# Kernel optimization log

Hardware: AMD Instinct MI355X
Metric: run time of the kernel (lower is better)

The kernel has to match this reference:

```python
"""Hybrid decoder trunk: DEPTH layers, each = [pre-RMSNorm -> one combined input projection ->
parallel causal token mixers (mLSTM matrix memory | multi-scale causal pooling | differential
attention with QK-norm + rotary) -> per-branch projection to D_MODEL -> per-channel sigmoid-gated
sum -> one output projection -> residual] then [pre-RMSNorm -> SwiGLU FFN -> residual].

Input  x: (BATCH, SEQ, D_MODEL) float32.
Output   : (BATCH, SEQ, D_MODEL) residual stream after DEPTH layers.
"""
import math
import jax, jax.numpy as jnp
from jax import lax
import numpy as np

D_MODEL = 1024
BATCH = 8
SEQ = 4096
DEPTH = 2

M_HEADS = 4
M_DH = D_MODEL // M_HEADS
M_W = M_HEADS * M_DH
M_CHUNK = 128
CONV_W = 4
POOL_WINDOWS = (2, 4, 8, 16)
POOL_GROUPS = 4
POOL_W = D_MODEL
POOL_G = POOL_W // POOL_GROUPS
A_HEADS = 8
A_DK = 64
A_DV = 2 * A_DK
A_QK_W = A_HEADS * 2 * A_DK
A_V_W = A_HEADS * A_DV
Q_BLOCK = 128
ROPE_THETA = 10000.0
N_BRANCH = 3
FF = -(-8 * D_MODEL // (3 * 256)) * 256
NORM_EPS = 1e-6
NEG_BIG = -1e30

SPLIT_SIZES = (M_W, M_W, M_W, M_W, M_HEADS, M_HEADS, POOL_W, A_QK_W, A_QK_W, A_V_W, N_BRANCH * D_MODEL)
N_IN = sum(SPLIT_SIZES)


def rmsnorm(x, g):
    xf = x.astype(jnp.float32)
    y = xf * lax.rsqrt(jnp.mean(xf * xf, axis=-1, keepdims=True) + NORM_EPS)
    return (y * g.astype(jnp.float32)).astype(x.dtype)


def rope(x):
    S, d = x.shape[-2], x.shape[-1]
    half = d // 2
    inv = ROPE_THETA ** (-jnp.arange(half, dtype=jnp.float32) / half)
    ang = jnp.arange(S, dtype=jnp.float32)[:, None] * inv[None, :]
    cos, sin = jnp.cos(ang), jnp.sin(ang)
    xf = x.astype(jnp.float32)
    x1, x2 = xf[..., :half], xf[..., half:]
    return jnp.concatenate([x1 * cos - x2 * sin, x2 * cos + x1 * sin], axis=-1).astype(x.dtype)


def causal_conv(u, w):
    C = u.shape[-1]
    return lax.conv_general_dilated(u, w[:, None, :].astype(u.dtype), window_strides=(1,),
                                    padding=((CONV_W - 1, 0),),
                                    dimension_numbers=('NWC', 'WIO', 'NWC'),
                                    feature_group_count=C)


def mlstm_chunkwise(q, k, v, i_pre, f_pre):
    """Stabilised mLSTM in chunkwise-parallel form.
    q,k,v: (B,H,S,Dh) f32; i_pre,f_pre: (B,H,S) f32. Returns (C_t q_t)/max(|n_t.q_t|,1) as (B,H,S,Dh)."""
    B, H, S, Dh = q.shape
    L = M_CHUNK
    NC = S // L
    q = q.reshape(B, H, NC, L, Dh) * (Dh ** -0.5)
    k = k.reshape(B, H, NC, L, Dh)
    v = v.reshape(B, H, NC, L, Dh)
    li = i_pre.reshape(B, H, NC, L)
    lf = jax.nn.log_sigmoid(f_pre).reshape(B, H, NC, L)
    b = jnp.cumsum(lf, axis=-1)
    g = b[..., -1]
    w_state = g[..., None] - b + li
    m_loc = jnp.max(w_state, axis=-1)
    e_state = jnp.exp(w_state - m_loc[..., None])
    C_loc = jnp.einsum('bhcsk,bhcsv->bhckv', k * e_state[..., None], v)
    n_loc = jnp.einsum('bhcs,bhcsk->bhck', e_state, k)

    def step(carry, inp):
        C, n, m = carry
        g_c, m_c, C_c, n_c = inp
        m_new = jnp.maximum(g_c + m, m_c)
        a = jnp.exp(g_c + m - m_new)
        bb = jnp.exp(m_c - m_new)
        C_new = a[..., None, None] * C + bb[..., None, None] * C_c
        n_new = a[..., None] * n + bb[..., None] * n_c
        return (C_new, n_new, m_new), (C, n, m)

    init = (jnp.zeros((B, H, Dh, Dh), jnp.float32), jnp.zeros((B, H, Dh), jnp.float32),
            jnp.full((B, H), NEG_BIG, jnp.float32))
    xs = (jnp.moveaxis(g, 2, 0), jnp.moveaxis(m_loc, 2, 0), jnp.moveaxis(C_loc, 2, 0), jnp.moveaxis(n_loc, 2, 0))
    _, (C_prev, n_prev, m_prev) = lax.scan(step, init, xs)
    C_prev = jnp.moveaxis(C_prev, 0, 2)
    n_prev = jnp.moveaxis(n_prev, 0, 2)
    m_prev = jnp.moveaxis(m_prev, 0, 2)

    causal = jnp.tril(jnp.ones((L, L), dtype=bool))
    Dm = jnp.where(causal, b[..., :, None] - b[..., None, :] + li[..., None, :], -jnp.inf)
    m_inter = b + m_prev[..., None]
    m_t = jnp.maximum(m_inter, jnp.max(Dm, axis=-1))
    P = jnp.exp(Dm - m_t[..., None])
    Sqk = jnp.einsum('bhcjd,bhcsd->bhcjs', q, k) * P
    inter = jnp.exp(m_inter - m_t)
    num = jnp.einsum('bhcjs,bhcsv->bhcjv', Sqk, v) + inter[..., None] * jnp.einsum('bhcjk,bhckv->bhcjv', q, C_prev)
    den = jnp.sum(Sqk, axis=-1) + inter * jnp.einsum('bhcjk,bhck->bhcj', q, n_prev)
    h = num / jnp.maximum(jnp.abs(den), jnp.exp(-m_t))[..., None]
    return h.reshape(B, H, S, Dh)


def pool_mixer(u, w_pool, scale):
    B, S, _ = u.shape
    uf = u.astype(jnp.float32)
    cs = jnp.concatenate([jnp.zeros((B, 1, POOL_W), jnp.float32), jnp.cumsum(uf, axis=1)], axis=1)
    pos1 = jnp.arange(1, S + 1)
    means = []
    for gi, w in enumerate(POOL_WINDOWS):
        c = cs[..., gi * POOL_G:(gi + 1) * POOL_G]
        lo = jnp.concatenate([jnp.zeros((B, w - 1, POOL_G), jnp.float32), c[:, :S - w + 1]], axis=1)
        cnt = jnp.minimum(pos1, w).astype(jnp.float32)
        means.append((c[:, 1:] - lo) / cnt[None, :, None])
    pooled = jnp.concatenate(means, axis=-1) - uf
    y = jnp.einsum('bsgi,gio->bsgo', pooled.reshape(B, S, POOL_GROUPS, POOL_G),
                   w_pool.astype(jnp.float32)).reshape(B, S, POOL_W)
    return (y * scale.astype(jnp.float32)).astype(u.dtype)


def diff_attention(q, k, v, lam):
    B, H, _, S, dk = q.shape
    nb = S // Q_BLOCK
    qb = jnp.moveaxis(q.reshape(B, H, 2, nb, Q_BLOCK, dk), 3, 0)
    kpos = jnp.arange(S)
    scale = dk ** -0.5

    def block(args):
        q_blk, blk = args
        s = jnp.einsum('bhcqd,bhckd->bhcqk', q_blk, k).astype(jnp.float32) * scale
        qpos = blk * Q_BLOCK + jnp.arange(Q_BLOCK)
        s = jnp.where(kpos[None, :] <= qpos[:, None], s, -jnp.inf)
        p = jax.nn.softmax(s, axis=-1)
        a = p[:, :, 0] - lam * p[:, :, 1]
        return jnp.einsum('bhqk,bhkd->bhqd', a, v.astype(jnp.float32))

    out = lax.map(block, (qb, jnp.arange(nb)))
    return jnp.moveaxis(out, 0, 2).reshape(B, H, S, v.shape[-1]).astype(v.dtype)


def hybrid_mixer(x, layer_idx, g_mix, w_in, b_if, conv_qk, w_m_out, w_pool, pool_scale,
                 g_qk, lam_p, g_diff_head, w_diff_out, w_out):
    B, S, _ = x.shape
    h = rmsnorm(x, g_mix)
    proj = h @ w_in
    mq, mk, mv, mo, mi, mf, pu, aq, ak, av, gate_pre = jnp.split(
        proj, np.cumsum(SPLIT_SIZES)[:-1].tolist(), axis=-1)

    qk = jax.nn.silu(causal_conv(jnp.concatenate([mq, mk], axis=-1), conv_qk))
    mq, mk = jnp.split(qk, 2, axis=-1)

    def heads(t):
        return t.reshape(B, S, M_HEADS, M_DH).transpose(0, 2, 1, 3).astype(jnp.float32)

    i_pre = (mi + b_if[:M_HEADS]).astype(jnp.float32).transpose(0, 2, 1)
    f_pre = (mf + b_if[M_HEADS:]).astype(jnp.float32).transpose(0, 2, 1)
    hm = mlstm_chunkwise(heads(mq), heads(mk), heads(mv), i_pre, f_pre)
    hm = hm.transpose(0, 2, 1, 3).reshape(B, S, M_W).astype(x.dtype)
    y_m = (jax.nn.sigmoid(mo) * hm) @ w_m_out

    y_p = pool_mixer(pu, w_pool, pool_scale)

    q = aq.reshape(B, S, A_HEADS, 2, A_DK).transpose(0, 2, 3, 1, 4)
    k = ak.reshape(B, S, A_HEADS, 2, A_DK).transpose(0, 2, 3, 1, 4)
    q = rope(rmsnorm(q, g_qk[0]))
    k = rope(rmsnorm(k, g_qk[1]))
    v = av.reshape(B, S, A_HEADS, A_DV).transpose(0, 2, 1, 3)
    lam_init = 0.8 - 0.6 * math.exp(-0.3 * layer_idx)
    lp = lam_p.astype(jnp.float32)
    lam = jnp.exp(jnp.sum(lp[0] * lp[1])) - jnp.exp(jnp.sum(lp[2] * lp[3])) + lam_init
    o = diff_attention(q, k, v, lam)
    o = rmsnorm(o, g_diff_head) * (1.0 - lam_init)
    y_a = o.transpose(0, 2, 1, 3).reshape(B, S, A_V_W) @ w_diff_out

    g_m, g_p, g_a = jnp.split(jax.nn.sigmoid(gate_pre), N_BRANCH, axis=-1)
    merged = g_m * y_m + g_p * y_p + g_a * y_a
    return merged @ w_out


def swiglu_ffn(x, g_ffn, w_gate_up, w_down):
    h = rmsnorm(x, g_ffn)
    gate, up = jnp.split(h @ w_gate_up, 2, axis=-1)
    return (jax.nn.silu(gate) * up) @ w_down


def setup_inputs(seed: int = 0) -> dict:
    key = jax.random.key(seed)
    ks = jax.random.split(key, 18)
    f32 = jnp.float32

    def nrm(k, shape, scale):
        return jax.random.normal(k, shape, f32) * scale

    x = nrm(ks[0], (BATCH, SEQ, D_MODEL), 1.0)
    g_mix = 1.0 + nrm(ks[1], (DEPTH, D_MODEL), 0.02)
    w_in = nrm(ks[2], (DEPTH, D_MODEL, N_IN), D_MODEL ** -0.5)
    b_i = nrm(ks[3], (DEPTH, M_HEADS), 0.1)
    b_f = jnp.linspace(3.0, 6.0, M_HEADS, dtype=f32)[None, :] + nrm(ks[4], (DEPTH, M_HEADS), 0.1)
    b_if = jnp.concatenate([b_i, b_f], axis=-1)
    conv_qk = nrm(ks[5], (DEPTH, CONV_W, 2 * M_W), CONV_W ** -0.5)
    w_m_out = nrm(ks[6], (DEPTH, M_W, D_MODEL), M_W ** -0.5)
    w_pool = nrm(ks[7], (DEPTH, POOL_GROUPS, POOL_G, POOL_G), POOL_G ** -0.5)
    pool_scale = 1.0 + nrm(ks[8], (DEPTH, POOL_W), 0.02)
    g_qk = 1.0 + nrm(ks[9], (DEPTH, 2, A_DK), 0.02)
    lam_p = nrm(ks[10], (DEPTH, 4, A_DK), 0.1)
    g_diff_head = 1.0 + nrm(ks[11], (DEPTH, A_DV), 0.02)
    w_diff_out = nrm(ks[12], (DEPTH, A_V_W, D_MODEL), A_V_W ** -0.5)
    w_out = nrm(ks[13], (DEPTH, D_MODEL, D_MODEL), D_MODEL ** -0.5)
    g_ffn = 1.0 + nrm(ks[14], (DEPTH, D_MODEL), 0.02)
    w_gate_up = nrm(ks[15], (DEPTH, D_MODEL, 2 * FF), D_MODEL ** -0.5)
    w_down = nrm(ks[16], (DEPTH, FF, D_MODEL), FF ** -0.5)
    return {"x": x, "g_mix": g_mix, "w_in": w_in, "b_if": b_if, "conv_qk": conv_qk,
            "w_m_out": w_m_out, "w_pool": w_pool, "pool_scale": pool_scale, "g_qk": g_qk,
            "lam_p": lam_p, "g_diff_head": g_diff_head, "w_diff_out": w_diff_out, "w_out": w_out,
            "g_ffn": g_ffn, "w_gate_up": w_gate_up, "w_down": w_down}


def reference(x, g_mix, w_in, b_if, conv_qk, w_m_out, w_pool, pool_scale, g_qk, lam_p,
              g_diff_head, w_diff_out, w_out, g_ffn, w_gate_up, w_down):
    for l in range(DEPTH):
        x = x + hybrid_mixer(x, l, g_mix[l], w_in[l], b_if[l], conv_qk[l], w_m_out[l], w_pool[l],
                             pool_scale[l], g_qk[l], lam_p[l], g_diff_head[l], w_diff_out[l], w_out[l])
        x = x + swiglu_ffn(x, g_ffn[l], w_gate_up[l], w_down[l])
    return x
```

## Files before the change

kernel.hip:

```cpp
#include <hip/hip_runtime.h>
#include <hip/hip_cooperative_groups.h>
#include <cstdio>
#include <cstdint>
namespace cg = cooperative_groups;
namespace pg8 {
#define PG8_LAS __attribute__((address_space(3)))
typedef unsigned short bf16_t;
typedef short bf16x8 __attribute__((ext_vector_type(8)));
typedef float f32x4 __attribute__((ext_vector_type(4)));
typedef unsigned u32x4 __attribute__((ext_vector_type(4)));
constexpr int BM = 256, BK = 64, HALF = 128, HTB = HALF * BK * 2  , STAGE_BYTES = 8 * HTB, NXCD = 8, WGM = 8;

__host__ __device__ __forceinline__ int lds_byte(int r, int c) { const int st = (r >> 4) * 2 + (c >> 5), rr = r & 15, cc = c & 31, ob = rr * 64 + cc * 2; return st * 1024 + (ob ^ (((ob >> 9) & 1) << 5)); }
__host__ __device__ __forceinline__ void stage_rc(int b, int& R, int& C) { const int st = b / 1024, sb = b % 1024, swz = sb ^ (((sb >> 9) & 1) << 5); R = (st >> 1) * 16 + swz / 64; C = (st & 1) * 32 + (swz % 64) / 2; }
__host__ __device__ __forceinline__ int perm32(int rho) { const int n = rho >> 4, i = rho & 15; return 8 * (i >> 2) + 4 * n + (i & 3); }

struct Unit { int pm, pn; };
struct Gemm { const bf16_t* A; const bf16_t* Bt; int M, N, K, lda, a_pn_off; };

struct StaticOrder {
    int nM, nN, nwg, G, c;
    __host__ __device__ void init(int M, int N, int G_, int c_) { nM = M / BM; nN = N / BM; nwg = nM * nN; G = G_; c = c_; }
    __host__ __device__ bool next(int i, Unit& u) const {
        const long L = (long)i * G + c; if (L >= nwg) return false;
// ... 361 lines not shown
#pragma unroll
    for (int j = 0; j < 4; ++j) { const int n = (lane >> 3) + 8 * j; const LAS float* s = scr + (8 * c) * 33 + n;
        const float sc = rowscale ? rowscale[n] : 1.0f;
        u32x4 o; o.x = cvt_pk_bf16(s[0 * 33] * sc, s[1 * 33] * sc); o.y = cvt_pk_bf16(s[2 * 33] * sc, s[3 * 33] * sc); o.z = cvt_pk_bf16(s[4 * 33] * sc, s[5 * 33] * sc); o.w = cvt_pk_bf16(s[6 * 33] * sc, s[7 * 33] * sc);
        *(u32x4*)(WT + (size_t)(dstrow0 + n) * K + k0 + 8 * c) = o; }
    LDS_WAIT();
}
__device__ __forceinline__ void phase_weights(const Args& a, int l, LAS unsigned char* lds) {
    const int tid = my_tid(), lane = tid & 63, wave = tid >> 6;
    LAS float* scr = (LAS float*)(lds + wave * 8704);
    const int gw = blockIdx.x * 8 + wave, NGW = gridDim.x * 8;
    unsigned char* ws = a.ws;
    const float* w_in = a.in[2] + (size_t)l * DM * NIN;
    const float* w_mo = a.in[5] + (size_t)l * DM * DM;
    const float* w_pool = a.in[6] + (size_t)l * 4 * 256 * 256;
    const float* pscale = a.in[7] + (size_t)l * DM;
    const float* w_diff = a.in[11] + (size_t)l * DM * DM;
    const float* w_out = a.in[12] + (size_t)l * DM * DM;
    const float* w_gu = a.in[14] + (size_t)l * DM * 2 * FF;
    const float* w_dn = a.in[15] + (size_t)l * FF * DM;
    constexpr int I0 = 16 * (NP / 32), I1 = 16 * 32, I2 = 4 * 4 * 8, I3 = I1, I4 = I1, I5 = 16 * (2 * FF / 32), I6 = (FF / 64) * 32;
    constexpr int NIT = I0 + I1 + I2 + I3 + I4 + I5 + I6;
    for (int it = gw; it < NIT; it += NGW) {
        int r = it;
        if (r < I0) { const int nb = r % (NP / 32), kb = r / (NP / 32), n0 = nb * 32; cvt_item(w_in, NIN, kb * 64, n0 < 4096 ? n0 : n0 + 8, (bf16_t*)(ws + WS_WIN), DM, n0, nullptr, scr, lane); continue; } r -= I0;
        if (r < I1) { const int nb = r % 32, kb = r / 32; cvt_item(w_mo, DM, kb * 64, nb * 32, (bf16_t*)(ws + WS_WMO), DM, nb * 32, nullptr, scr, lane); continue; } r -= I1;
        if (r < I2) { const int g = r / 32, q = r % 32, nb = q % 8, kb = q / 8; cvt_item(w_pool + g * 65536, 256, kb * 64, nb * 32, (bf16_t*)(ws + WS_WPOOL), 256, g * 256 + nb * 32, pscale + g * 256 + nb * 32, scr, lane); continue; } r -= I2;
        if (r < I3) { const int nb = r % 32, kb = r / 32; cvt_item(w_diff, DM, kb * 64, nb * 32, (bf16_t*)(ws + WS_WDIFF), DM, nb * 32, nullptr, scr, lane); continue; } r -= I3;
        if (r < I4) { const int nb = r % 32, kb = r / 32; cvt_item(w_out, DM, kb * 64, nb * 32, (bf16_t*)(ws + WS_WOUT), DM, nb * 32, nullptr, scr, lane); continue; } r -= I4;
        if (r < I5) { const int nb = r % (2 * FF / 32), kb = r / (2 * FF / 32), n0 = nb * 32, pn = n0 >> 8, wi = n0 & 255;
            const int sc0 = wi < 128 ? 128 * pn + wi : FF + 128 * pn + (wi - 128);
            cvt_item(w_gu, 2 * FF, kb * 64, sc0, (bf16_t*)(ws + WS_WGU), DM, n0, nullptr, scr, lane); continue; } r -= I5;
        { const int nb = r % 32, kb = r / 32; cvt_item(w_dn, DM, kb * 64, nb * 32, (bf16_t*)(ws + WS_WDN), FF, nb * 32, nullptr, scr, lane); }
    }
    if (l == 0) {
        float2* tab = (float2*)(ws + WS_ROPE);
        for (int e = blockIdx.x * NTHR + tid; e < SEQ * 32; e += gridDim.x * NTHR) {
            const int pos = e >> 5, i = e & 31;
            double inv = 1.0; const double rr = 0.74989420933245582730;
            for (int j = 0; j < i; ++j) inv *= rr;
            const double t2 = inv * inv; double cs = 1.0, sn = inv, tc = 1.0, tsn = inv;
#pragma unroll
            for (int n = 1; n <= 12; ++n) { tc *= -t2 / (double)((2 * n - 1) * (2 * n)); cs += tc; tsn *= -t2 / (double)((2 * n) * (2 * n + 1)); sn += tsn; }
            double zr = 1.0, zi = 0.0, br = cs, bi = sn;
            for (int b = 0; b < 12; ++b) { if ((pos >> b) & 1) { const double nr = zr * br - zi * bi, ni = zr * bi + zi * br; zr = nr; zi = ni; } const double sr = br * br - bi * bi, si = 2.0 * br * bi; br = sr; bi = si; }
            tab[e] = make_float2((float)zr, (float)zi);
        }
    }
}

template <bool GATES>
__device__ __forceinline__ void phase_norm(const float* x, const float* gain, bf16_t* hn, int nrows, const float* w_in_l, const float* bif, float* gif, LAS unsigned char* lds) {
    const int tid = my_tid(), lane = tid & 63, wave = tid >> 6;
    LAS float* wif = (LAS float*)lds;
    f32x4 wr[GATES ? 8 : 1][4];
    if (GATES) {
        for (int i = 0; i < 16; ++i) { const int idx = tid + NTHR * i, k = idx >> 3, e = idx & 7; wif[e * 1024 + k] = w_in_l[(size_t)k * NIN + 4096 + e]; }
        __syncthreads();
#pragma unroll
        for (int e = 0; e < 8; ++e)
#pragma unroll
            for (int j = 0; j < 4; ++j) wr[e][j] = *(const LAS f32x4*)(wif + e * 1024 + 4 * lane + 256 * j);
    }
    const int gw = blockIdx.x * 8 + wave, NGW = gridDim.x * 8;
    f32x4 gv[4];
#pragma unroll
    for (int j = 0; j < 4; ++j) gv[j] = *(const f32x4*)(gain + 4 * lane + 256 * j);
    f32x4 v[4], nx[4];
    if (gw < nrows) { const f32x4* xr = (const f32x4*)(x + (size_t)gw * DM) + lane;
#pragma unroll
        for (int j = 0; j < 4; ++j) nx[j] = xr[64 * j]; }
    for (int row = gw; row < nrows; row += NGW) {
        float ss = 0.f;
#pragma unroll
        for (int j = 0; j < 4; ++j) v[j] = nx[j];
        if (row + NGW < nrows) { const f32x4* xr = (const f32x4*)(x + (size_t)(row + NGW) * DM) + lane;
#pragma unroll
            for (int j = 0; j < 4; ++j) nx[j] = xr[64 * j]; }
#pragma unroll
        for (int j = 0; j < 4; ++j) ss += (v[j].x * v[j].x + v[j].y * v[j].y) + (v[j].z * v[j].z + v[j].w * v[j].w);
        const float rstd = 1.0f / sqrtf(wave_sum(ss) * (1.0f / DM) + 1e-6f);
        u32x2* o8 = (u32x2*)(hn + (size_t)row * DM) + lane;
#pragma unroll
        for (int j = 0; j < 4; ++j) { v[j] = v[j] * rstd * gv[j]; u32x2 w; w.x = cvt_pk_bf16(v[j].x, v[j].y); w.y = cvt_pk_bf16(v[j].z, v[j].w); o8[64 * j] = w; }
        if (GATES) {
            float ga[8];
#pragma unroll
            for (int e = 0; e < 8; ++e) { float s = 0.f;
#pragma unroll
                for (int j = 0; j < 4; ++j) { const f32x4 w = wr[e][j]; s += (v[j].x * w.x + v[j].y * w.y) + (v[j].z * w.z + v[j].w * w.w); }
                ga[e] = s; }
            float h4[4], h2[2], h1;
            { const bool up = (lane & 32) != 0;
#pragma unroll
              for (int i = 0; i < 4; ++i) { const float mine = up ? ga[4 + i] : ga[i], other = up ? ga[i] : ga[4 + i]; h4[i] = mine + __shfl_xor(other, 32); } }
            { const bool up = (lane & 16) != 0;
#pragma unroll
              for (int i = 0; i < 2; ++i) { const float mine = up ? h4[2 + i] : h4[i], other = up ? h4[i] : h4[2 + i]; h2[i] = mine + __shfl_xor(other, 16); } }
            { const bool up = (lane & 8) != 0; const float mine = up ? h2[1] : h2[0], other = up ? h2[0] : h2[1]; h1 = mine + __shfl_xor(other, 8); }
            h1 += __shfl_xor(h1, 4); h1 += __shfl_xor(h1, 2); h1 += __shfl_xor(h1, 1);
            if ((lane & 7) == 0) {
                const int e = 4 * (lane >> 5) + 2 * ((lane >> 4) & 1) + ((lane >> 3) & 1);
                const float pre = h1 + bif[e];
                gif[(size_t)row * 8 + e] = (e < 4) ? pre : (fminf(pre, 0.f) - log1pf(__expf(-fabsf(pre))));
            }
        }
    }
    __syncthreads();
}

constexpr int PIT = 544;
constexpr int XOFF = 0, YOFF = 128 * PIT, VECOFF = 2 * 128 * PIT;
__device__ __forceinline__ void load_plain(LAS char* dst, const bf16_t* src, size_t gpitch, int tid) {
#pragma unroll
    for (int i = 0; i < 8; ++i) { const int id = tid + NTHR * i, row = id >> 5, cc = id & 31;
        const u32x4 v = *(const u32x4*)(src + (size_t)row * gpitch + cc * 8);
        *(LAS u32x4*)(dst + row * PIT + cc * 16) = v; }
}
__device__ __forceinline__ void load_plain_issue(u32x4 (&pre)[8], const bf16_t* src, size_t gpitch, int tid) {
#pragma unroll
    for (int i = 0; i < 8; ++i) { const int id = tid + NTHR * i, row = id >> 5, cc = id & 31; pre[i] = *(const u32x4*)(src + (size_t)row * gpitch + cc * 8); }
}
__device__ __forceinline__ void load_plain_commit(LAS char* dst, const u32x4 (&pre)[8], int tid) {
#pragma unroll
    for (int i = 0; i < 8; ++i) { const int id = tid + NTHR * i, row = id >> 5, cc = id & 31; *(LAS u32x4*)(dst + row * PIT + cc * 16) = pre[i]; }
}
__device__ __forceinline__ void load_conv(LAS char* dst, const bf16_t* src, int pos0, const float* cw  , const LAS float* rowscale, float cscale, int tid) {
    const int cg = tid & 31, rs = tid >> 5, r0 = rs * 8;
    u32x4 rw[11];
#pragma unroll
    for (int j = 0; j < 11; ++j) { const int rr = r0 - 3 + j;
        if (j >= 3 || pos0 + rr >= 0) rw[j] = *(const u32x4*)(src + (ptrdiff_t)rr * PP + cg * 8); else rw[j] = (u32x4){0u, 0u, 0u, 0u}; }
    float w[4][8];
#pragma unroll
    for (int j = 0; j < 4; ++j) { const f32x4 a = *(const f32x4*)(cw + j * 2048 + cg * 8), b = *(const f32x4*)(cw + j * 2048 + cg * 8 + 4);
        w[j][0] = a.x; w[j][1] = a.y; w[j][2] = a.z; w[j][3] = a.w; w[j][4] = b.x; w[j][5] = b.y; w[j][6] = b.z; w[j][7] = b.w; }
    float sc8[8];
#pragma unroll
    for (int r = 0; r < 8; ++r) sc8[r] = rowscale ? rowscale[r0 + r] : cscale;
    float u[3][8];
#pragma unroll
    for (int j = 0; j < 3; ++j) unpack8(rw[j], u[j]);
#pragma unroll
    for (int r = 0; r < 8; ++r) {
        float x[8]; unpack8(rw[3 + r], x);
        const float sc = sc8[r];
        float o[8];
#pragma unroll
        for (int e = 0; e < 8; ++e) { const float cv = (w[0][e] * u[0][e] + w[1][e] * u[1][e]) + (w[2][e] * u[2][e] + w[3][e] * x[e]); o[e] = cv * fsigmoid(cv) * sc;
            u[0][e] = u[1][e]; u[1][e] = u[2][e]; u[2][e] = x[e]; }
        *(LAS u32x4*)(dst + (r0 + r) * PIT + cg * 16) = pack8(o);
    }
}
__device__ __forceinline__ void load_gates(LAS float* vec, const float* gif, int t0, int h, int tid) {
    LAS float* li = vec; LAS float* bc = vec + 128; LAS float* tot = vec + 256;
    const int lane = tid & 63;
    float v = 0.f;
    if (tid < 128) { li[tid] = gif[(size_t)(t0 + tid) * 8 + h]; v = gif[(size_t)(t0 + tid) * 8 + 4 + h];
#pragma unroll
        for (int o = 1; o < 64; o <<= 1) { const float uu = __shfl_up(v, o); if (lane >= o) v += uu; }
        if (tid == 63) tot[0] = v; }
    __syncthreads();
    if (tid < 128) { if (tid >= 64) v += tot[0]; bc[tid] = v; }
}

__device__ __forceinline__ void m1_item(LAS char* lds, const bf16_t* proj, const float* gif, bf16_t* Cst, float* nst, float* gch, float* mloc, const float* convw, int bhl, int c) {
    const int tid = my_tid(), lane = tid & 63, wid = __builtin_amdgcn_readfirstlane(tid >> 6), g = lane >> 4, fr = lane & 15;
    const int bl = bhl >> 2, h = bhl & 3, item = bhl * 32 + c, t0 = bl * SEQ + c * 128;
    LAS char* X = lds + XOFF; LAS char* Y = lds + YOFF; LAS float* vec = (LAS float*)(lds + VECOFF);
    LAS float* li = vec; LAS float* bc = vec + 128; LAS float* es = vec + 272;
    load_gates(vec, gif, t0, h, tid);
    __syncthreads();
    const float gtot = bc[127];
    const float w0 = gtot - bc[lane] + li[lane], w1 = gtot - bc[lane + 64] + li[lane + 64];
    const float ml = wave_max(fmaxf(w0, w1));
    if (tid < 128) es[tid] = __expf(gtot - bc[tid] + li[tid] - ml);
    if (tid == 0) { gch[item] = gtot; mloc[item] = ml; }
    __syncthreads();
    { u32x4 pv[8]; load_plain_issue(pv, proj + SEC(C_MV) + (size_t)t0 * PP + h * 256, PP, tid);
      load_conv(X, proj + SEC(C_MK) + (size_t)t0 * PP + h * 256, c * 128, convw + 1024 + h * 256, es, 1.0f, tid);
      load_plain_commit(Y, pv, tid); }
    __syncthreads();
    { float sn = 0.f; const LAS char* xc = X + ((tid >> 8) * 64) * PIT + (tid & 255) * 2;
#pragma unroll 16
        for (int r = 0; r < 64; ++r) sn += __uint_as_float((unsigned)(*(const LAS unsigned short*)(xc + r * PIT)) << 16);
        vec[400 + tid] = sn; }
    bf16_t* Co = Cst + (size_t)item * 65536;
#pragma unroll 1
    for (int hk = 0; hk < 2; ++hk) {
        f32x4 acc[2][8];
#pragma unroll
        for (int i = 0; i < 2; ++i)
#pragma unroll
            for (int j = 0; j < 8; ++j) acc[i][j] = (f32x4){0.f, 0.f, 0.f, 0.f};
        const LAS char* Xh = X + hk * 256;
#pragma unroll 1
        for (int t = 0; t < 4; ++t) {
            const bf16x8 v0 = trfrag(Y, PIT, 32 * t, 16 * (2 * wid), lane), v1 = trfrag(Y, PIT, 32 * t, 16 * (2 * wid + 1), lane);
            bf16x8 kf[8];
#pragma unroll
            for (int kb = 0; kb < 8; ++kb) kf[kb] = trfrag(Xh, PIT, 32 * t, 16 * kb, lane);
            __builtin_amdgcn_sched_barrier(0);
#pragma unroll
            for (int kb = 0; kb < 8; ++kb) { acc[0][kb] = mfma16(v0, kf[kb], acc[0][kb]); acc[1][kb] = mfma16(v1, kf[kb], acc[1][kb]); }
        }
#pragma unroll
        for (int i = 0; i < 2; ++i)
#pragma unroll
            for (int kb = 0; kb < 8; ++kb) { u32x2 w; w.x = cvt_pk_bf16(acc[i][kb][0], acc[i][kb][1]); w.y = cvt_pk_bf16(acc[i][kb][2], acc[i][kb][3]);
                *(u32x2*)(Co + (size_t)(128 * hk + 16 * kb + fr) * 256 + 16 * (2 * wid + i) + 4 * g) = w; }
    }
    __syncthreads();
    if (tid < 256) nst[(size_t)item * 256 + tid] = vec[400 + tid] + vec[656 + tid];
    __syncthreads();
}

__device__ __forceinline__ void phase_scan(bf16_t* Cst, float* nst, const float* gch, const float* mloc, float* mprev) {
    const int tid = my_tid();
    for (int i = blockIdx.x * NTHR + tid; i < NBH * 8192 + NBH * 256; i += gridDim.x * NTHR) {
        if (i < NBH * 8192) {
            const int bh = i >> 13, e8 = i & 8191;
            float st[8];
#pragma unroll
            for (int e = 0; e < 8; ++e) st[e] = 0.f;
            float m = -1e30f;
            for (int c0 = 0; c0 < 32; c0 += 8) {
                u32x4 ld[8];
#pragma unroll
                for (int j = 0; j < 8; ++j) ld[j] = *(const u32x4*)(Cst + ((size_t)(bh * 32 + c0 + j) * 65536 + e8 * 8));
#pragma unroll
                for (int j = 0; j < 8; ++j) { const int c = c0 + j; const float gc = gch[bh * 32 + c], mc = mloc[bh * 32 + c];
                    const float mn = fmaxf(gc + m, mc), aa = __expf(gc + m - mn), bb = __expf(mc - mn);
                    float lc[8]; unpack8(ld[j], lc);
                    *(u32x4*)(Cst + ((size_t)(bh * 32 + c) * 65536 + e8 * 8)) = pack8(st);
#pragma unroll
                    for (int e = 0; e < 8; ++e) st[e] = aa * st[e] + bb * lc[e];
                    if (e8 == 0) mprev[bh * 32 + c] = m;
                    m = mn; }
            }
        } else {
            const int j = i - NBH * 8192, bh = j >> 8, k = j & 255;
            float st = 0.f, m = -1e30f;
            for (int c = 0; c < 32; ++c) { const float gc = gch[bh * 32 + c], mc = mloc[bh * 32 + c];
                const float mn = fmaxf(gc + m, mc), aa = __expf(gc + m - mn), bb = __expf(mc - mn);
                const size_t o = (size_t)(bh * 32 + c) * 256 + k; const float lc = nst[o]; nst[o] = st; st = aa * st + bb * lc; m = mn; }
        }
    }
}

__device__ __forceinline__ void m3_item(LAS char* lds, bf16_t* proj, const float* gif, const bf16_t* Cst, const float* nst, const float* mprev, const float* convw, int bhl, int c) {
    const int tid = my_tid(), lane = tid & 63, wid = __builtin_amdgcn_readfirstlane(tid >> 6), g = lane >> 4, fr = lane & 15;
    const int bl = bhl >> 2, h = bhl & 3, item = bhl * 32 + c, t0 = bl * SEQ + c * 128;
    LAS char* X = lds + XOFF; LAS char* Y = lds + YOFF; LAS float* vec = (LAS float*)(lds + VECOFF);
    LAS float* li = vec; LAS float* bc = vec + 128; LAS float* npv = vec + 272;
    load_gates(vec, gif, t0, h, tid);
    if (tid < 256) npv[tid] = nst[(size_t)item * 256 + tid];
    load_conv(X, proj + SEC(C_MQ) + (size_t)t0 * PP + h * 256, c * 128, convw + h * 256, nullptr, 0.0625f, tid);
    load_conv(Y, proj + SEC(C_MK) + (size_t)t0 * PP + h * 256, c * 128, convw + 1024 + h * 256, nullptr, 1.0f, tid);
    __syncthreads();
    const int j0 = 16 * wid, jj = j0 + fr;
    bf16x8 pf[4]; float den, inter, mt;
    u32x4 pre[8];
    load_plain_issue(pre, Cst + (size_t)item * 65536, 256, tid);
    {
        f32x4 S[8];
#pragma unroll
        for (int sb = 0; sb < 8; ++sb) S[sb] = (f32x4){0.f, 0.f, 0.f, 0.f};
#pragma unroll 1
        for (int t = 0; t < 8; ++t) { const bf16x8 qb = rowfrag(X, PIT, j0, 32 * t, lane);
            bf16x8 kf[8];
#pragma unroll
            for (int sb = 0; sb < 8; ++sb) kf[sb] = rowfrag(Y, PIT, 16 * sb, 32 * t, lane);
            __builtin_amdgcn_sched_barrier(0);
#pragma unroll
            for (int sb = 0; sb < 8; ++sb) S[sb] = mfma16(kf[sb], qb, S[sb]); }
        float qn = 0.f;
        { const LAS char* qr = X + jj * PIT + (64 * g) * 2;
#pragma unroll 2
            for (int i = 0; i < 8; ++i) { const u32x4 v = *(const LAS u32x4*)(qr + 16 * i); float f[8]; unpack8(v, f);
                const f32x4 n0 = *(const LAS f32x4*)(npv + 64 * g + 8 * i), n1 = *(const LAS f32x4*)(npv + 64 * g + 8 * i + 4);
                qn += (f[0] * n0.x + f[1] * n0.y) + (f[2] * n0.z + f[3] * n0.w) + (f[4] * n1.x + f[5] * n1.y) + (f[6] * n1.z + f[7] * n1.w); } }
        qn += __shfl_xor(qn, 16); qn += __shfl_xor(qn, 32);
        const float bj = bc[jj], mp = mprev[item];
        float rmax = -INFINITY;
#pragma unroll
        for (int sb = 0; sb < 8; ++sb) { const f32x4 b4 = *(const LAS f32x4*)(bc + 16 * sb + 4 * g), l4 = *(const LAS f32x4*)(li + 16 * sb + 4 * g);
#pragma unroll
            for (int r = 0; r < 4; ++r) { const int s = 16 * sb + 4 * g + r; const float dm = (s <= jj) ? (bj - b4[r] + l4[r]) : -INFINITY; rmax = fmaxf(rmax, dm); } }
        rmax = fmaxf(rmax, __shfl_xor(rmax, 16)); rmax = fmaxf(rmax, __shfl_xor(rmax, 32));
        const float minter = bj + mp; mt = fmaxf(minter, rmax); inter = __expf(minter - mt);
        den = 0.f;
#pragma unroll
        for (int sb = 0; sb < 8; ++sb) { const f32x4 b4 = *(const LAS f32x4*)(bc + 16 * sb + 4 * g), l4 = *(const LAS f32x4*)(li + 16 * sb + 4 * g);
#pragma unroll
            for (int r = 0; r < 4; ++r) { const int s = 16 * sb + 4 * g + r; const float p = (s <= jj) ? __expf(bj - b4[r] + l4[r] - mt) : 0.f; const float v = S[sb][r] * p; S[sb][r] = v; den += v; } }
        den += __shfl_xor(den, 16); den += __shfl_xor(den, 32);
        den += inter * qn;
#pragma unroll
        for (int t = 0; t < 4; ++t) { u32x4 w; w.x = cvt_pk_bf16(S[2 * t][0], S[2 * t][1]); w.y = cvt_pk_bf16(S[2 * t][2], S[2 * t][3]); w.z = cvt_pk_bf16(S[2 * t + 1][0], S[2 * t + 1][1]); w.w = cvt_pk_bf16(S[2 * t + 1][2], S[2 * t + 1][3]); pf[t] = __builtin_bit_cast(bf16x8, w); }
    }
    f32x4 acc[16];
#pragma unroll
    for (int j = 0; j < 16; ++j) acc[j] = (f32x4){0.f, 0.f, 0.f, 0.f};
#pragma unroll 1
    for (int half = 0; half < 2; ++half) {
        __syncthreads();
        load_plain_commit(Y, pre, tid);
        if (half == 0) load_plain_issue(pre, Cst + (size_t)item * 65536 + 32768, 256, tid);
        else load_plain_issue(pre, proj + SEC(C_MV) + (size_t)t0 * PP + h * 256, PP, tid);
        __syncthreads();
#pragma unroll 1
        for (int t = 0; t < 4; ++t) { const bf16x8 qb = rowfrag_perm(X, PIT, j0, half * 128 + 32 * t, lane);
#pragma unroll
            for (int hb = 0; hb < 2; ++hb) {
                bf16x8 cf[8];
#pragma unroll
                for (int nb = 0; nb < 8; ++nb) cf[nb] = trfrag(Y, PIT, 32 * t, 16 * (8 * hb + nb), lane);
                __builtin_amdgcn_sched_barrier(0);
#pragma unroll
                for (int nb = 0; nb < 8; ++nb) acc[8 * hb + nb] = mfma16(cf[nb], qb, acc[8 * hb + nb]); } }
    }
#pragma unroll
    for (int nb = 0; nb < 16; ++nb) acc[nb] = acc[nb] * inter;
    __syncthreads();
    load_plain_commit(X, pre, tid);
    __syncthreads();
#pragma unroll
    for (int t = 0; t < 4; ++t) if (2 * t <= wid) {
        bf16x8 vf[16];
#pragma unroll
        for (int nb = 0; nb < 16; ++nb) vf[nb] = trfrag(X, PIT, 32 * t, 16 * nb, lane);
        __builtin_amdgcn_sched_barrier(0);
#pragma unroll
        for (int nb = 0; nb < 16; ++nb) acc[nb] = mfma16(vf[nb], pf[t], acc[nb]); }
    const float rdn = 1.0f / fmaxf(fabsf(den), __expf(-mt));
    bf16_t* op = proj + SEC(C_MO) + (size_t)(t0 + jj) * PP + h * 256 + 4 * g;
    u32x2 sgv[16];
#pragma unroll
    for (int nb = 0; nb < 16; ++nb) sgv[nb] = *(const u32x2*)(op + 16 * nb);
#pragma unroll
    for (int nb = 0; nb < 16; ++nb) { const u32x2 sg = sgv[nb];
        u32x2 w; w.x = cvt_pk_bf16(acc[nb][0] * rdn * bflo(sg.x), acc[nb][1] * rdn * bfhi(sg.x)); w.y = cvt_pk_bf16(acc[nb][2] * rdn * bflo(sg.y), acc[nb][3] * rdn * bfhi(sg.y));
        *(u32x2*)(op + 16 * nb) = w; }
    __syncthreads();
}

__device__ __forceinline__ void phase_qkprep(bf16_t* proj, const float* gqk  , const float2* rope) {
    const int tid = my_tid(), lane = tid & 63, wave = tid >> 6;
    const int gw = blockIdx.x * 8 + wave, NGW = gridDim.x * 8;
    const int grp = lane >> 2, u = lane & 3;
    for (int it = gw; it < TG * 2; it += NGW) {
        const int row = it >> 1, which = it & 1, pos = row & (SEQ - 1);
        bf16_t* p = proj + (which ? SEC(C_AK) : SEC(C_AQ)) + (size_t)row * PP + grp * 64 + 8 * u;
        const u32x4 a = *(const u32x4*)p, b = *(const u32x4*)(p + 32);
        float x1[8], x2[8]; unpack8(a, x1); unpack8(b, x2);
        float ss = 0.f;
#pragma unroll
        for (int e = 0; e < 8; ++e) ss += x1[e] * x1[e] + x2[e] * x2[e];
        ss += __shfl_xor(ss, 1); ss += __shfl_xor(ss, 2);
        const float rstd = 1.0f / sqrtf(ss * (1.0f / 64.0f) + 1e-6f) * (which ? 1.0f : 0.125f * 1.4426950408889634f);
        const float* gq = gqk + which * 64 + 8 * u;
        const float2* cs = rope + (size_t)pos * 32 + 8 * u;
        float o1[8], o2[8];
#pragma unroll
        for (int e = 0; e < 8; ++e) { const float y1 = x1[e] * rstd * gq[e], y2 = x2[e] * rstd * gq[32 + e]; const float2 t = cs[e]; o1[e] = y1 * t.x - y2 * t.y; o2[e] = y2 * t.x + y1 * t.y; }
        *(u32x4*)p = pack8(o1); *(u32x4*)(p + 32) = pack8(o2);
    }
// ... 105 lines not shown
        _Pragma("unroll") for (int tt = 0; tt < 2; ++tt) { u32x4 w; w.x = cvt_pk_bf16(S[2 * tt][0], S[2 * tt][1]); w.y = cvt_pk_bf16(S[2 * tt][2], S[2 * tt][3]); \
            w.z = cvt_pk_bf16(S[2 * tt + 1][0], S[2 * tt + 1][1]); w.w = cvt_pk_bf16(S[2 * tt + 1][2], S[2 * tt + 1][3]); P[tt] = __builtin_bit_cast(bf16x8, w); } } while (0)
    ATT_EXPPACK(s0, p0);
#pragma unroll
    for (int i = 0; i < 8; ++i) { __builtin_amdgcn_sched_group_barrier(0x008, 1, 0); __builtin_amdgcn_sched_group_barrier(0x002, 3, 0); }
    __builtin_amdgcn_sched_barrier(0);
    bf16x8 va[8], vb[8];
#pragma unroll
    for (int nb = 0; nb < 8; ++nb) va[nb] = trfrag(Vb, APIT, 0, 16 * nb, lane);
#pragma unroll
    for (int nb = 0; nb < 8; ++nb) vb[nb] = trfrag(Vb, APIT, 32, 16 * nb, lane);
    __builtin_amdgcn_sched_barrier(0);
    Oe[0] = mfma16(onesf, p0[0], Oe[0]);
#pragma unroll
    for (int nb = 0; nb < 8; ++nb) O[0][nb] = mfma16(va[nb], p0[0], O[0][nb]);
    Oe[0] = mfma16(onesf, p0[1], Oe[0]);
#pragma unroll
    for (int nb = 0; nb < 8; ++nb) O[0][nb] = mfma16(vb[nb], p0[1], O[0][nb]);
    ATT_EXPPACK(s1, p1);
#pragma unroll
    for (int i = 0; i < 18; ++i) { __builtin_amdgcn_sched_group_barrier(0x008, 1, 0); __builtin_amdgcn_sched_group_barrier(0x002, 2, 0); }
    __builtin_amdgcn_sched_barrier(0);
    Oe[1] = mfma16(onesf, p1[0], Oe[1]);
#pragma unroll
    for (int nb = 0; nb < 8; ++nb) O[1][nb] = mfma16(va[nb], p1[0], O[1][nb]);
    Oe[1] = mfma16(onesf, p1[1], Oe[1]);
#pragma unroll
    for (int nb = 0; nb < 8; ++nb) O[1][nb] = mfma16(vb[nb], p1[1], O[1][nb]);
#undef ATT_EXPPACK
}
__device__ __forceinline__ void attn_item(LAS char* lds, bf16_t* proj, int bl, int h, int qb, float lam, float oscale, const float* gdh, float smax) {
    const int tid = my_tid(), lane = tid & 63, wid = __builtin_amdgcn_readfirstlane(tid >> 6), g = lane >> 4, fr = lane & 15;
    const size_t rowbase = (size_t)bl * SEQ; const int q0 = qb * 128, qpos = q0 + 16 * wid + fr;
    bf16_t* qp = proj + SEC(C_AQ) + (rowbase + qpos) * PP + h * 128;
    bf16x8 qf[2][2];
#pragma unroll
    for (int c = 0; c < 2; ++c)
#pragma unroll
        for (int ks = 0; ks < 2; ++ks) qf[c][ks] = *(const bf16x8*)(qp + c * 64 + 32 * ks + 8 * g);
    f32x4 O[2][8], Oe[2];
#pragma unroll
    for (int c = 0; c < 2; ++c) { Oe[c] = (f32x4){0.f, 0.f, 0.f, 0.f};
#pragma unroll
        for (int nb = 0; nb < 8; ++nb) O[c][nb] = (f32x4){0.f, 0.f, 0.f, 0.f}; }
    const f32x4 negM = (f32x4){-smax, -smax, -smax, -smax};
    const short one16 = (fr == 0) ? (short)0x3F80 : (short)0;
    const bf16x8 onesf = (bf16x8){one16, one16, one16, one16, one16, one16, one16, one16};
    const int NT = 2 * (qb + 1);
    const int sr0 = tid >> 4, sc = tid & 15;
    const bf16_t* kg = proj + SEC(C_AK) + (rowbase + sr0) * PP + h * 128 + sc * 8;
    const bf16_t* vg = proj + SEC(C_AV) + (rowbase + sr0) * PP + h * 128 + sc * 8;
    const int soff = sr0 * APIT + sc * 16;
    u32x4 kr[2], vr[2];
#define ATT_LOAD(tile) do { _Pragma("unroll") for (int i = 0; i < 2; ++i) { kr[i] = *(const u32x4*)(kg + (size_t)(64 * (tile) + 32 * i) * PP); vr[i] = *(const u32x4*)(vg + (size_t)(64 * (tile) + 32 * i) * PP); } } while (0)
#define ATT_STORE(buf) do { LAS char* nb_ = lds + (buf) * ABUF; _Pragma("unroll") for (int i = 0; i < 2; ++i) { *(LAS u32x4*)(nb_ + soff + 32 * i * APIT) = kr[i]; *(LAS u32x4*)(nb_ + ATILE + soff + 32 * i * APIT) = vr[i]; } } while (0)
    ATT_LOAD(0); ATT_STORE(0);
    __syncthreads();
    const int qmaxw = q0 + 16 * wid + 15;
    int t = 0;
    for (; t < NT - 2; ++t) {
        ATT_LOAD(t + 1);
        const LAS char* Kb = lds + (t & 1) * ABUF;
#if ATT_FAST
        attn_step_fast(Kb, Kb + ATILE, lane, qf, negM, onesf, O, Oe);
#else
        { bf16x8 pq[2][2]; attn_qkexp(Kb, 64 * t, q0, wid, lane, g, qpos, qf, negM, pq); attn_pv(Kb + ATILE, lane, pq, onesf, O, Oe); }
#endif
        ATT_STORE((t + 1) & 1);
        BAR_LDS();
    }
    bf16x8 pf[2][2];
    for (; t < NT; ++t) {
        const int k0 = 64 * t;
        if (t + 1 < NT) ATT_LOAD(t + 1);
        if (k0 <= qmaxw) {
            const LAS char* Kb = lds + (t & 1) * ABUF;
            attn_qkexp(Kb, k0, q0, wid, lane, g, qpos, qf, negM, pf);
            attn_pv(Kb + ATILE, lane, pf, onesf, O, Oe);
        }
        if (t + 1 < NT) ATT_STORE((t + 1) & 1);
        BAR_LDS();
    }
#undef ATT_LOAD
#undef ATT_STORE
    const float l0 = __shfl(Oe[0][0], fr), l1 = __shfl(Oe[1][0], fr);
    const float r0 = 1.0f / l0, r1 = lam / l1;
    float ss = 0.f;
#pragma unroll
    for (int nb = 0; nb < 8; ++nb)
#pragma unroll
        for (int r = 0; r < 4; ++r) { const float o = O[0][nb][r] * r0 - O[1][nb][r] * r1; O[0][nb][r] = o; ss += o * o; }
    ss += __shfl_xor(ss, 16); ss += __shfl_xor(ss, 32);
    const float rstd = 1.0f / sqrtf(ss * (1.0f / 128.0f) + 1e-6f) * oscale;
    f32x4 ggv[8];
#pragma unroll
    for (int nb = 0; nb < 8; ++nb) ggv[nb] = *(const f32x4*)(gdh + 16 * nb + 4 * g);
#pragma unroll
    for (int nb = 0; nb < 8; ++nb) { const f32x4 gg = ggv[nb];
        u32x2 w; w.x = cvt_pk_bf16(O[0][nb][0] * rstd * gg.x, O[0][nb][1] * rstd * gg.y); w.y = cvt_pk_bf16(O[0][nb][2] * rstd * gg.z, O[0][nb][3] * rstd * gg.w);
        *(u32x2*)(qp + ((ptrdiff_t)SEC(C_PU) - (ptrdiff_t)SEC(C_AQ)) + 16 * nb + 4 * g) = w; }
}

#ifndef PH_ONLY
#define PH_ONLY -1
#endif
#define PHO(n) (PH_ONLY < 0 || PH_ONLY == (n))
#ifndef PROJ_ALIGN
#define PROJ_ALIGN true
#endif
#ifndef ATT_FAST
#define ATT_FAST 1
#endif
#ifndef DUP_K
#define DUP_K -1
#endif
__global__ void __launch_bounds__(NTHR, 2) fwd_kernel(Args a) {
    extern __shared__ __attribute__((aligned(16))) unsigned char lds_raw[];
    LAS unsigned char* lds = (LAS unsigned char*)lds_raw;
    cg::grid_group grid = cg::this_grid();
    unsigned char* ws = a.ws;
    bf16_t* proj = (bf16_t*)(ws + WS_PROJ);
    bf16_t* hn = (bf16_t*)(ws + WS_HN);
    bf16_t* Cst = (bf16_t*)(ws + WS_CST);
    float* gif = (float*)(ws + WS_GIF);
    float* gch = (float*)(ws + WS_MV); float* mloc = gch + 512; float* mprev = gch + 1024;
    float* nst = (float*)(ws + WS_NST);
    const int G = gridDim.x, bx = blockIdx.x;
    unsigned* barw = (unsigned*)ws;
    volatile LAS unsigned* bst = (volatile LAS unsigned*)(lds + LDS_BYTES - 64);
    if (threadIdx.x < 2) bst[threadIdx.x] = 0u;
    if (bx == 0) for (int i = threadIdx.x; i < XCD_BAR_WORDS; i += NTHR) barw[i] = 0u;
    __syncthreads();
    XcdBarrier xb; xb.bar = barw; xb.x = 0; xb.st = bst;
    bool xb_ready = false;
    for (int ph = a.ph_lo; ph < a.ph_hi; ++ph) {
        const int l = ph / 18, idx = ph % 18;
        const float* xsrc = (l == 0) ? a.in[0] : a.out;
        if (PHO(0) && idx == 0) {
            phase_weights(a, l, lds);
        } else if (idx <= 14) {
            const int grp = (idx - 1) / 7, k = (idx - 1) % 7;
            const size_t rowoff = (size_t)grp * TG;
            if (PHO(1) && k == 0) {
                for (int rep = 0; rep < (DUP_K == 0 ? 2 : 1); ++rep)
                phase_norm<true>(xsrc + rowoff * DM, a.in[1] + l * DM, hn, TG, a.in[2] + (size_t)l * DM * NIN, a.in[3] + l * 8, gif, lds);
            } else if (PHO(2) && k == 1) {
                pg8::Gemm gm{hn, (const bf16_t*)(ws + WS_WIN), TG, NP, DM, DM, 0}; pg8::StaticOrder S; S.init(TG, NP, G, bx);
                pg8::EpiProj E{proj, PP, (size_t)TG * 1024};
                for (int rep = 0; rep < (DUP_K == 1 ? 2 : 1); ++rep)
                pg8::gemm_phase<pg8::EpiProj, pg8::StaticOrder, PROJ_ALIGN, true>(lds, gm, S, E);
            } else if (PHO(3) && k == 2) {
                const float* convw = a.in[4] + (size_t)l * 4 * 2048;
                for (int rep = 0; rep < (DUP_K == 2 ? 2 : 1); ++rep)
                for (int it = bx; it < NBH * 32; it += G) m1_item((LAS char*)lds, proj, gif, Cst, nst, gch, mloc, convw, it >> 5, it & 31);
                phase_qkprep(proj, a.in[8] + l * 128, (const float2*)(ws + WS_ROPE));
                phase_pool(proj, hn);
            } else if (PHO(4) && k == 3) {
                phase_scan(Cst, nst, gch, mloc, mprev);
                const float* lp = a.in[9] + l * 256;
                float s01 = 0.f, s23 = 0.f;
                for (int i = 0; i < 64; ++i) { s01 += lp[i] * lp[64 + i]; s23 += lp[128 + i] * lp[192 + i]; }
                float mgq = 0.f, mgk = 0.f; { const float* gq = a.in[8] + l * 128; for (int i = 0; i < 64; ++i) { mgq = fmaxf(mgq, fabsf(gq[i])); mgk = fmaxf(mgk, fabsf(gq[64 + i])); } }
                const float smax = 64.0f * mgq * mgk * (0.125f * 1.4426950408889634f) * 1.01f + 0.25f;
                const float lam_init = 0.8f - 0.6f * expf(-0.3f * (float)l);
                const float lam = expf(s01) - expf(s23) + lam_init;
                for (int rep = 0; rep < (DUP_K == 3 ? 2 : 1); ++rep)
                for (int i = bx; i < GB * 8 * 32; i += G) {
                    const int r = i >> 8, j = i & 255, x = j & 7, y = j >> 3, bh = x + 8 * r, qb = (r & 1) ? 31 - y : y;
                    attn_item((LAS char*)lds, proj, bh >> 3, bh & 7, qb, lam, 1.0f - lam_init, a.in[10] + l * 128, smax);
                }
            } else if (PHO(5) && k == 4) {
                const float* convw = a.in[4] + (size_t)l * 4 * 2048;
                for (int it = bx; it < NBH * 32; it += G) m3_item((LAS char*)lds, proj, gif, Cst, nst, mprev, convw, it >> 5, it & 31);
            } else if (PHO(6) && k == 5) {
#pragma unroll 1
                for (int brr = 0; brr < (DUP_K == 5 ? 6 : 3); ++brr) { const int br = brr % 3;
                    pg8::Gemm gm; gm.M = TG; gm.N = DM;
                    if (br == 0) { gm.A = proj + SEC(C_MO); gm.Bt = (const bf16_t*)(ws + WS_WMO); gm.K = DM; gm.lda = PP; gm.a_pn_off = 0; }
                    else if (br == 1) { gm.A = hn; gm.Bt = (const bf16_t*)(ws + WS_WPOOL); gm.K = 256; gm.lda = DM; gm.a_pn_off = 256; }
                    else { gm.A = proj + SEC(C_PU); gm.Bt = (const bf16_t*)(ws + WS_WDIFF); gm.K = DM; gm.lda = PP; gm.a_pn_off = 0; }
                    pg8::StaticOrder S; S.init(TG, DM, G, bx);
                    pg8::EpiMerge E{proj + SEC(C_MQ), proj + SEC(C_GT) + (size_t)br * ((size_t)TG * 1024), PP, br == 0 ? 1 : 0};
                    pg8::gemm_phase<pg8::EpiMerge, pg8::StaticOrder, true, true>(lds, gm, S, E);
                }
            } else if (PHO(7)) {
                pg8::Gemm gm{proj + SEC(C_MQ), (const bf16_t*)(ws + WS_WOUT), TG, DM, DM, PP, 0}; pg8::StaticOrder S; S.init(TG, DM, G, bx);
                pg8::EpiResid E{xsrc + rowoff * DM, a.out + rowoff * DM, DM};
                pg8::gemm_phase<pg8::EpiResid, pg8::StaticOrder, true, true>(lds, gm, S, E);
            }
        } else if (PHO(8) && idx == 15) {
            phase_norm<false>(a.out, a.in[13] + l * DM, hn, TT, nullptr, nullptr, nullptr, lds);
        } else if (PHO(9) && idx == 16) {
            pg8::Gemm gm{hn, (const bf16_t*)(ws + WS_WGU), TT, 2 * FF, DM, DM, 0}; pg8::StaticOrder S; S.init(TT, 2 * FF, G, bx);
            pg8::EpiSwiGLU E{proj, FF};
            for (int rep = 0; rep < (DUP_K == 16 ? 2 : 1); ++rep)
            pg8::gemm_phase<pg8::EpiSwiGLU, pg8::StaticOrder, true, true>(lds, gm, S, E);
        } else if (PHO(10)) {
            pg8::Gemm gm{proj, (const bf16_t*)(ws + WS_WDN), TT, DM, FF, FF, 0}; pg8::StaticOrder S; S.init(TT, DM, G, bx);
            pg8::EpiResid E{a.out, a.out, DM};
            pg8::gemm_phase<pg8::EpiResid, pg8::StaticOrder, true, true>(lds, gm, S, E);
        }
        if (ph + 1 < a.ph_hi) {
            if (!xb_ready) { grid.sync(); xb = xcd_barrier_post(barw, bst); xb_ready = true; }
            else { xcd_barrier(xb); if (DUP_K == 100) { xcd_barrier(xb); xcd_barrier(xb); } }
        }
    }
}

extern "C" void kernel_launch(void* const* d_in, const int* in_sizes, int n_in, void* d_out, int out_size, void* d_ws, size_t ws_size, hipStream_t stream) {
    static int grid = 0;
    if (grid == 0) {
        if (n_in != 16 || out_size != TT * DM || ws_size < WS_END) { fprintf(stderr, "kernel_launch: unexpected shapes / workspace (%d inputs, out %d, ws %zu)\n", n_in, out_size, ws_size); grid = -1; return; }
        int dev = 0, cus = 0, per_cu = 0;
        hipGetDevice(&dev); hipDeviceGetAttribute(&cus, hipDeviceAttributeMultiprocessorCount, dev);
        hipFuncSetAttribute((const void*)fwd_kernel, hipFuncAttributeMaxDynamicSharedMemorySize, LDS_BYTES);
        hipOccupancyMaxActiveBlocksPerMultiprocessor(&per_cu, (const void*)fwd_kernel, NTHR, LDS_BYTES);
        (void)hipGetLastError();
        if (per_cu < 1) per_cu = 1;
        grid = cus * 1;
        if (grid <= 0) grid = 256;
    }
    if (grid < 0) return;
    Args a{};
    for (int i = 0; i < 16; ++i) a.in[i] = (const float*)d_in[i];
    a.out = (float*)d_out; a.ws = (unsigned char*)d_ws; a.ph_lo = 0; a.ph_hi = 36;
    void* args[] = {&a};
    hipError_t e = hipLaunchCooperativeKernel((const void*)fwd_kernel, dim3(grid), dim3(NTHR), args, LDS_BYTES, stream);
    if (e != hipSuccess) fprintf(stderr, "cooperative launch failed: %s (grid %d)\n", hipGetErrorString(e), grid);
}
```

Baseline: 5.242 ms.

## Software-pipeline mLSTM chunk-state loads across work items in m1 phase

Turns the per-item m1 routine into a persistent loop that prefetches the next item's conv K rows and gate values into registers while the current item's MFMA state computation runs. Global-load latency for each chunk is meant to overlap with compute instead of stalling at the start of every item. The K-fragment loads in the inner MFMA loop are also split into two halves of four, which lowers register pressure and offsets the extra prefetch registers (11 u32x4 plus gate scalars). This adds register usage that could reduce occupancy, and __syncthreads is replaced by BAR_LDS barriers.

```diff
diff --git a/kernel.hip b/kernel.hip
--- a/kernel.hip
+++ b/kernel.hip
@@ -537,6 +537,35 @@
         *(LAS u32x4*)(dst + (r0 + r) * PIT + cg * 16) = pack8(o);
     }
 }
+__device__ __forceinline__ void load_conv_issue(u32x4 (&rw)[11], const bf16_t* src, int pos0, int tid) {
+    const int cg = tid & 31, r0 = (tid >> 5) * 8;
+#pragma unroll
+    for (int j = 0; j < 11; ++j) { const int rr = r0 - 3 + j;
+        if (j >= 3 || pos0 + rr >= 0) rw[j] = *(const u32x4*)(src + (ptrdiff_t)rr * PP + cg * 8); else rw[j] = (u32x4){0u, 0u, 0u, 0u}; }
+}
+__device__ __forceinline__ void load_conv_finish(LAS char* dst, const u32x4 (&rw)[11], const float* cw, const LAS float* rowscale, float cscale, int tid) {
+    const int cg = tid & 31, r0 = (tid >> 5) * 8;
+    float w[4][8];
+#pragma unroll
+    for (int j = 0; j < 4; ++j) { const f32x4 a = *(const f32x4*)(cw + j * 2048 + cg * 8), b = *(const f32x4*)(cw + j * 2048 + cg * 8 + 4);
+        w[j][0] = a.x; w[j][1] = a.y; w[j][2] = a.z; w[j][3] = a.w; w[j][4] = b.x; w[j][5] = b.y; w[j][6] = b.z; w[j][7] = b.w; }
+    float sc8[8];
+#pragma unroll
+    for (int r = 0; r < 8; ++r) sc8[r] = rowscale ? rowscale[r0 + r] : cscale;
+    float u[3][8];
+#pragma unroll
+    for (int j = 0; j < 3; ++j) unpack8(rw[j], u[j]);
+#pragma unroll
+    for (int r = 0; r < 8; ++r) {
+        float x[8]; unpack8(rw[3 + r], x);
+        const float sc = sc8[r];
+        float o[8];
+#pragma unroll
+        for (int e = 0; e < 8; ++e) { const float cv = (w[0][e] * u[0][e] + w[1][e] * u[1][e]) + (w[2][e] * u[2][e] + w[3][e] * x[e]); o[e] = cv * fsigmoid(cv) * sc;
+            u[0][e] = u[1][e]; u[1][e] = u[2][e]; u[2][e] = x[e]; }
+        *(LAS u32x4*)(dst + (r0 + r) * PIT + cg * 16) = pack8(o);
+    }
+}
 __device__ __forceinline__ void load_gates(LAS float* vec, const float* gif, int t0, int h, int tid) {
     LAS float* li = vec; LAS float* bc = vec + 128; LAS float* tot = vec + 256;
     const int lane = tid & 63;
@@ -549,55 +578,73 @@
     if (tid < 128) { if (tid >= 64) v += tot[0]; bc[tid] = v; }
 }
 
-__device__ __forceinline__ void m1_item(LAS char* lds, const bf16_t* proj, const float* gif, bf16_t* Cst, float* nst, float* gch, float* mloc, const float* convw, int bhl, int c) {
+__device__ __forceinline__ void m1_phase(LAS char* lds, const bf16_t* proj, const float* gif, bf16_t* Cst, float* nst, float* gch, float* mloc, const float* convw, int bx, int G) {
     const int tid = my_tid(), lane = tid & 63, wid = __builtin_amdgcn_readfirstlane(tid >> 6), g = lane >> 4, fr = lane & 15;
-    const int bl = bhl >> 2, h = bhl & 3, item = bhl * 32 + c, t0 = bl * SEQ + c * 128;
     LAS char* X = lds + XOFF; LAS char* Y = lds + YOFF; LAS float* vec = (LAS float*)(lds + VECOFF);
-    LAS float* li = vec; LAS float* bc = vec + 128; LAS float* es = vec + 272;
-    load_gates(vec, gif, t0, h, tid);
-    __syncthreads();
-    const float gtot = bc[127];
-    const float w0 = gtot - bc[lane] + li[lane], w1 = gtot - bc[lane + 64] + li[lane + 64];
-    const float ml = wave_max(fmaxf(w0, w1));
-    if (tid < 128) es[tid] = __expf(gtot - bc[tid] + li[tid] - ml);
-    if (tid == 0) { gch[item] = gtot; mloc[item] = ml; }
-    __syncthreads();
-    { u32x4 pv[8]; load_plain_issue(pv, proj + SEC(C_MV) + (size_t)t0 * PP + h * 256, PP, tid);
-      load_conv(X, proj + SEC(C_MK) + (size_t)t0 * PP + h * 256, c * 128, convw + 1024 + h * 256, es, 1.0f, tid);
-      load_plain_commit(Y, pv, tid); }
-    __syncthreads();
-    { float sn = 0.f; const LAS char* xc = X + ((tid >> 8) * 64) * PIT + (tid & 255) * 2;
+    LAS float* li = vec; LAS float* bc = vec + 128; LAS float* tot = vec + 256; LAS float* es = vec + 272;
+    u32x4 rk[11]; float liv = 0.f, lfv = 0.f;
+#define M1_ISSUE(it_) do { const int bhl_ = (it_) >> 5, c_ = (it_) & 31, h_ = bhl_ & 3, t0_ = (bhl_ >> 2) * SEQ + c_ * 128; \
+        load_conv_issue(rk, proj + SEC(C_MK) + (size_t)t0_ * PP + h_ * 256, c_ * 128, tid); \
+        if (tid < 128) { liv = gif[(size_t)(t0_ + tid) * 8 + h_]; lfv = gif[(size_t)(t0_ + tid) * 8 + 4 + h_]; } } while (0)
+    if (bx >= NBH * 32) return;
+    M1_ISSUE(bx);
+    for (int it = bx; it < NBH * 32; it += G) {
+        const int bhl = it >> 5, h = bhl & 3, item = it;
+        u32x4 pv[8]; load_plain_issue(pv, proj + SEC(C_MV) + (size_t)((bhl >> 2) * SEQ + (it & 31) * 128) * PP + h * 256, PP, tid);
+        float v = lfv;
+        if (tid < 128) { li[tid] = liv;
+#pragma unroll
+            for (int o = 1; o < 64; o <<= 1) { const float uu = __shfl_up(v, o); if (lane >= o) v += uu; }
+            if (tid == 63) tot[0] = v; }
+        BAR_LDS();
+        if (tid < 128) { if (tid >= 64) v += tot[0]; bc[tid] = v; }
+        BAR_LDS();
+        const float gtot = bc[127];
+        const float w0 = gtot - bc[lane] + li[lane], w1 = gtot - bc[lane + 64] + li[lane + 64];
+        const float ml = wave_max(fmaxf(w0, w1));
+        if (tid < 128) es[tid] = __expf(gtot - bc[tid] + li[tid] - ml);
+        if (tid == 0) { gch[item] = gtot; mloc[item] = ml; }
+        BAR_LDS();
+        load_conv_finish(X, rk, convw + 1024 + h * 256, es, 1.0f, tid);
+        load_plain_commit(Y, pv, tid);
+        BAR_LDS();
+        if (it + G < NBH * 32) M1_ISSUE(it + G);
+        { float sn = 0.f; const LAS char* xc = X + ((tid >> 8) * 64) * PIT + (tid & 255) * 2;
 #pragma unroll 16
-        for (int r = 0; r < 64; ++r) sn += __uint_as_float((unsigned)(*(const LAS unsigned short*)(xc + r * PIT)) << 16);
-        vec[400 + tid] = sn; }
-    bf16_t* Co = Cst + (size_t)item * 65536;
+            for (int r = 0; r < 64; ++r) sn += __uint_as_float((unsigned)(*(const LAS unsigned short*)(xc + r * PIT)) << 16);
+            vec[400 + tid] = sn; }
+        bf16_t* Co = Cst + (size_t)item * 65536;
 #pragma unroll 1
-    for (int hk = 0; hk < 2; ++hk) {
-        f32x4 acc[2][8];
-#pragma unroll
-        for (int i = 0; i < 2; ++i)
-#pragma unroll
-            for (int j = 0; j < 8; ++j) acc[i][j] = (f32x4){0.f, 0.f, 0.f, 0.f};
-        const LAS char* Xh = X + hk * 256;
+        for (int hk = 0; hk < 2; ++hk) {
+            f32x4 acc[2][8];
+#pragma unroll
+            for (int i = 0; i < 2; ++i)
+#pragma unroll
+                for (int j = 0; j < 8; ++j) acc[i][j] = (f32x4){0.f, 0.f, 0.f, 0.f};
+            const LAS char* Xh = X + hk * 256;
 #pragma unroll 1
-        for (int t = 0; t < 4; ++t) {
-            const bf16x8 v0 = trfrag(Y, PIT, 32 * t, 16 * (2 * wid), lane), v1 = trfrag(Y, PIT, 32 * t, 16 * (2 * wid + 1), lane);
-            bf16x8 kf[8];
-#pragma unroll
-            for (int kb = 0; kb < 8; ++kb) kf[kb] = trfrag(Xh, PIT, 32 * t, 16 * kb, lane);
-            __builtin_amdgcn_sched_barrier(0);
-#pragma unroll
-            for (int kb = 0; kb < 8; ++kb) { acc[0][kb] = mfma16(v0, kf[kb], acc[0][kb]); acc[1][kb] = mfma16(v1, kf[kb], acc[1][kb]); }
+            for (int t = 0; t < 4; ++t) {
+                const bf16x8 v0 = trfrag(Y, PIT, 32 * t, 16 * (2 * wid), lane), v1 = trfrag(Y, PIT, 32 * t, 16 * (2 * wid + 1), lane);
+#pragma unroll
+                for (int kh = 0; kh < 2; ++kh) {
+                    bf16x8 kf[4];
+#pragma unroll
+                    for (int kb = 0; kb < 4; ++kb) kf[kb] = trfrag(Xh, PIT, 32 * t, 16 * (4 * kh + kb), lane);
+                    __builtin_amdgcn_sched_barrier(0);
+#pragma unroll
+                    for (int kb = 0; kb < 4; ++kb) { acc[0][4 * kh + kb] = mfma16(v0, kf[kb], acc[0][4 * kh + kb]); acc[1][4 * kh + kb] = mfma16(v1, kf[kb], acc[1][4 * kh + kb]); } }
+            }
+#pragma unroll
+            for (int i = 0; i < 2; ++i)
+#pragma unroll
+                for (int kb = 0; kb < 8; ++kb) { u32x2 w; w.x = cvt_pk_bf16(acc[i][kb][0], acc[i][kb][1]); w.y = cvt_pk_bf16(acc[i][kb][2], acc[i][kb][3]);
+                    *(u32x2*)(Co + (size_t)(128 * hk + 16 * kb + fr) * 256 + 16 * (2 * wid + i) + 4 * g) = w; }
         }
-#pragma unroll
-        for (int i = 0; i < 2; ++i)
-#pragma unroll
-            for (int kb = 0; kb < 8; ++kb) { u32x2 w; w.x = cvt_pk_bf16(acc[i][kb][0], acc[i][kb][1]); w.y = cvt_pk_bf16(acc[i][kb][2], acc[i][kb][3]);
-                *(u32x2*)(Co + (size_t)(128 * hk + 16 * kb + fr) * 256 + 16 * (2 * wid + i) + 4 * g) = w; }
-    }
-    __syncthreads();
-    if (tid < 256) nst[(size_t)item * 256 + tid] = vec[400 + tid] + vec[656 + tid];
-    __syncthreads();
+        BAR_LDS();
+        if (tid < 256) nst[(size_t)item * 256 + tid] = vec[400 + tid] + vec[656 + tid];
+        BAR_LDS();
+    }
+#undef M1_ISSUE
 }
 
 __device__ __forceinline__ void phase_scan(bf16_t* Cst, float* nst, const float* gch, const float* mloc, float* mprev) {
@@ -1009,7 +1056,7 @@
             } else if (PHO(3) && k == 2) {
                 const float* convw = a.in[4] + (size_t)l * 4 * 2048;
                 for (int rep = 0; rep < (DUP_K == 2 ? 2 : 1); ++rep)
-                for (int it = bx; it < NBH * 32; it += G) m1_item((LAS char*)lds, proj, gif, Cst, nst, gch, mloc, convw, it >> 5, it & 31);
+                m1_phase((LAS char*)lds, proj, gif, Cst, nst, gch, mloc, convw, bx, G);
                 phase_qkprep(proj, a.in[8] + l * 128, (const float2*)(ws + WS_ROPE));
                 phase_pool(proj, hn);
             } else if (PHO(4) && k == 3) {
```

After: 5.224 ms. No clear change (-0.4%).
